# Kernel tuning notes

Hardware: AMD Instinct MI355X
Metric: run time of the kernel (lower is better)

## Reference

```python
"""Bidirectional hybrid encoder trunk: DEPTH parallel-head-group layers.

Each layer: sandwich RMSNorm around ONE mixer sub-layer in which a single combined
input projection feeds three parallel head groups (2-D neighbourhood attention,
chunked gMLP spatial gating, Conformer convolution module). Each group is
multiplied by its own SiLU gate path, the groups are concatenated and passed
through ONE output projection.

Inputs:  x (BATCH, SEQ, D_MODEL) float32 plus per-layer parameters stacked on a
         leading DEPTH axis.
Output:  (BATCH, SEQ, D_MODEL)
"""
import jax, jax.numpy as jnp
from jax import lax
import numpy as np

D_MODEL = 2048
BATCH = 4
SEQ = 2048
DEPTH = 2

GRID_W = 64
WIN_H_MAX = 8
WIN_W = 16
A_HEAD_DIM = 128
D_A = D_MODEL // 2
A_HEADS = D_A // A_HEAD_DIM
CHUNK = 128
D_B = D_MODEL // 4
B_GROUPS = 4
B_GROUP_DIM = D_B // B_GROUPS
D_C = D_MODEL // 4
CONV_W = 31
D_MIX = D_A + D_B + D_C
SPLIT_SIZES = [D_A] * 4 + [D_B] * 3 + [D_C] * 3
D_IN = sum(SPLIT_SIZES)
EPS = 1e-6


def rms_norm(x, g):
    xf = x.astype(jnp.float32)
    y = xf * lax.rsqrt(jnp.mean(xf * xf, axis=-1, keepdims=True) + EPS)
    return (y * g.astype(jnp.float32)).astype(x.dtype)


def layer_norm(x, g, b):
    xf = x.astype(jnp.float32)
    mu = jnp.mean(xf, axis=-1, keepdims=True)
    xc = xf - mu
    var = jnp.mean(xc * xc, axis=-1, keepdims=True)
    y = xc * lax.rsqrt(var + EPS) * g.astype(jnp.float32) + b.astype(jnp.float32)
    return y.astype(x.dtype)


def neighbourhood_attention(q, k, v, rpb):
    """q,k,v: (B, T, D_A); rpb: (A_HEADS, 2*WIN_H_MAX-1, 2*WIN_W-1). Returns (B, T, D_A)."""
    bsz, t, _ = q.shape
    rows = t // GRID_W
    kh = min(WIN_H_MAX, rows)

    def to_grid(z):
        return z.reshape(bsz, rows, GRID_W, A_HEADS, A_HEAD_DIM).transpose(0, 3, 1, 2, 4)

    qg = to_grid(q) * (A_HEAD_DIM ** -0.5)
    kg = to_grid(k)
    vg = to_grid(v)
    cols = np.arange(GRID_W)
    col_start = np.clip(cols - WIN_W // 2, 0, GRID_W - WIN_W)
    col_idx = col_start[:, None] + np.arange(WIN_W)[None, :]
    dc = col_idx - cols[:, None] + (WIN_W - 1)
    rpb_f = rpb.astype(jnp.float32)

    def one_row(r):
        rs = jnp.clip(r - kh // 2, 0, rows - kh)
        k_rows = lax.dynamic_slice_in_dim(kg, rs, kh, axis=2)
        v_rows = lax.dynamic_slice_in_dim(vg, rs, kh, axis=2)
        k_win = k_rows[:, :, :, col_idx, :]
        v_win = v_rows[:, :, :, col_idx, :]
        q_row = lax.dynamic_index_in_dim(qg, r, axis=2, keepdims=False)
        s = jnp.einsum('bhwd,bhiwjd->bhwij', q_row, k_win).astype(jnp.float32)
        dr = rs + jnp.arange(kh) - r + (WIN_H_MAX - 1)
        bias = rpb_f[:, dr][:, :, dc].transpose(0, 2, 1, 3)
        s = s + bias[None]
        p = jax.nn.softmax(s.reshape(bsz, A_HEADS, GRID_W, kh * WIN_W), axis=-1)
        p = p.reshape(bsz, A_HEADS, GRID_W, kh, WIN_W).astype(v.dtype)
        return jnp.einsum('bhwij,bhiwjd->bhwd', p, v_win)

    out = lax.map(one_row, jnp.arange(rows))
    return out.transpose(1, 0, 3, 2, 4).reshape(bsz, t, D_A)


def spatial_gating(u, v, ln_g, ln_b, w_s, b_s):
    """gMLP spatial gating unit over chunks of CHUNK positions. u,v: (B,T,D_B)."""
    bsz, t, _ = u.shape
    u = jax.nn.gelu(u, approximate=False)
    v = layer_norm(jax.nn.gelu(v, approximate=False), ln_g, ln_b)
    vc = v.reshape(bsz, t // CHUNK, CHUNK, B_GROUPS, B_GROUP_DIM)
    s = jnp.einsum('gts,bnsgc->bntgc', w_s, vc) + b_s.T[None, None, :, :, None]
    return u * s.reshape(bsz, t, D_B)


def conformer_conv(a, b, conv_w, conv_b, ln_g, ln_b, pw_w, pw_b):
    """GLU -> centred depthwise conv (width CONV_W) -> channel norm -> swish -> pointwise."""
    h = a * jax.nn.sigmoid(b)
    h = lax.conv_general_dilated(
        h, conv_w, window_strides=(1,), padding=[(CONV_W // 2, CONV_W // 2)],
        dimension_numbers=('NWC', 'WIO', 'NWC'), feature_group_count=D_C) + conv_b
    h = jax.nn.silu(layer_norm(h, ln_g, ln_b))
    return h @ pw_w + pw_b


def setup_inputs(seed: int = 0) -> dict:
    key = jax.random.key(seed)
    ks = jax.random.split(key, 16)
    f32 = jnp.float32
    nrm = lambda k, shape, s: jax.random.normal(k, shape, f32) * s
    return {
        'x': nrm(ks[0], (BATCH, SEQ, D_MODEL), 1.0),
        'pre_norm_g': 1.0 + nrm(ks[1], (DEPTH, D_MODEL), 0.02),
        'w_in': nrm(ks[2], (DEPTH, D_MODEL, D_IN), D_MODEL ** -0.5),
        'attn_rpb': nrm(ks[3], (DEPTH, A_HEADS, 2 * WIN_H_MAX - 1, 2 * WIN_W - 1), 0.1),
        'sgu_ln_g': 1.0 + nrm(ks[4], (DEPTH, D_B), 0.02),
        'sgu_ln_b': nrm(ks[5], (DEPTH, D_B), 0.01),
        'sgu_w': nrm(ks[6], (DEPTH, B_GROUPS, CHUNK, CHUNK), CHUNK ** -0.5),
        'sgu_b': 1.0 + nrm(ks[7], (DEPTH, B_GROUPS, CHUNK), 0.01),
        'conv_w': nrm(ks[8], (DEPTH, CONV_W, 1, D_C), CONV_W ** -0.5),
        'conv_b': nrm(ks[9], (DEPTH, D_C), 0.01),
        'conv_ln_g': 1.0 + nrm(ks[10], (DEPTH, D_C), 0.02),
        'conv_ln_b': nrm(ks[11], (DEPTH, D_C), 0.01),
        'conv_pw_w': nrm(ks[12], (DEPTH, D_C, D_C), D_C ** -0.5),
        'conv_pw_b': nrm(ks[13], (DEPTH, D_C), 0.01),
        'w_out': nrm(ks[14], (DEPTH, D_MIX, D_MODEL), D_MIX ** -0.5),
        'post_norm_g': 1.0 + nrm(ks[15], (DEPTH, D_MODEL), 0.02),
    }


def reference(x, pre_norm_g, w_in, attn_rpb, sgu_ln_g, sgu_ln_b, sgu_w, sgu_b,
              conv_w, conv_b, conv_ln_g, conv_ln_b, conv_pw_w, conv_pw_b,
              w_out, post_norm_g):
    offsets = np.cumsum(SPLIT_SIZES)[:-1].tolist()
    for l in range(DEPTH):
        h = rms_norm(x, pre_norm_g[l])
        z = h @ w_in[l]
        q, k, v, g_a, u_b, v_b, g_b, a_c, b_c, g_c = jnp.split(z, offsets, axis=-1)
        y_a = neighbourhood_attention(q, k, v, attn_rpb[l]) * jax.nn.silu(g_a)
        y_b = spatial_gating(u_b, v_b, sgu_ln_g[l], sgu_ln_b[l], sgu_w[l], sgu_b[l]) * jax.nn.silu(g_b)
        y_c = conformer_conv(a_c, b_c, conv_w[l], conv_b[l], conv_ln_g[l], conv_ln_b[l],
                             conv_pw_w[l], conv_pw_b[l]) * jax.nn.silu(g_c)
        y = jnp.concatenate([y_a, y_b, y_c], axis=-1) @ w_out[l]
        x = x + rms_norm(y, post_norm_g[l])
    return x
```

## Files before the change

### kernel.hip

```cpp
#include <hip/hip_runtime.h>
#include <hip/hip_cooperative_groups.h>
#include <cstdio>
namespace cg = cooperative_groups;

#define LAS __attribute__((address_space(3)))
typedef unsigned short bf16_t;
typedef short bf16x8 __attribute__((ext_vector_type(8)));
typedef float f32x4 __attribute__((ext_vector_type(4)));
typedef float f32x2 __attribute__((ext_vector_type(2)));
typedef unsigned u32x4 __attribute__((ext_vector_type(4)));
typedef unsigned u32x2 __attribute__((ext_vector_type(2)));

constexpr int DM = 2048, NB = 4, SEQ = 2048, MTOK = NB * SEQ, DEPTH = 2;
constexpr int DIN = 7168, DMIX = 2048;
constexpr int OFF_Q = 0, OFF_K = 1024, OFF_V = 2048, OFF_GA = 3072, OFF_UB = 4096, OFF_VB = 4608, OFF_GB = 5120, OFF_AC = 5632, OFF_BC = 6144, OFF_GC = 6656;
constexpr float EPS = 1e-6f;

constexpr size_t MiB = 1u << 20;
constexpr size_t WS_WIN = 0;
constexpr size_t WS_WOUT = 56 * MiB;
constexpr size_t WS_PW = 72 * MiB;
constexpr size_t WS_SGW = 73 * MiB;
constexpr size_t WS_SSQ = 74 * MiB;
constexpr size_t WS_CTL = 75 * MiB;
constexpr size_t CTL_BYTES = 16384;
constexpr size_t WS_H = 76 * MiB;
constexpr size_t WS_Z = 108 * MiB;
constexpr size_t WS_VT = 220 * MiB;
constexpr size_t WS_YC = 236 * MiB;
constexpr size_t WS_Y = 268 * MiB;
constexpr size_t WS_X1 = 332 * MiB;
constexpr size_t WS_END = 396 * MiB;

constexpr int LDS_BYTES = 147456;

__device__ __forceinline__ unsigned cvt_pk_bf16(float lo, float hi) { unsigned r; asm volatile("v_cvt_pk_bf16_f32 %0, %1, %2" : "=v"(r) : "v"(lo), "v"(hi)); return r; }
__device__ __forceinline__ float bf_lo(unsigned w) { return __uint_as_float(w << 16); }
__device__ __forceinline__ float bf_hi(unsigned w) { return __uint_as_float(w & 0xffff0000u); }
__device__ __forceinline__ float wave_sum(float v) {
#pragma unroll
    for (int o = 1; o < 64; o <<= 1) v += __shfl_xor(v, o);
    return v;
}
__device__ __forceinline__ float gelu_f(float v) {
    const float av = fabsf(v), t = __builtin_amdgcn_rcpf(av * 0.2316418882f + 1.0f);
    float q = t * 0.5307027145f + (-0.7265760135f); q = q * t + 0.7107068705f; q = q * t + (-0.142248368f); q = q * t + 0.127414796f; q = q * t;
    const float e = __builtin_amdgcn_exp2f((v * v) * (-0.72134752044f));
    const float m = v * (q * e);
    return v < 0.f ? m : v - m;
}
__device__ __forceinline__ float sigmoid_f(float v) { return __builtin_amdgcn_rcpf(1.0f + __expf(-v)); }
__device__ __forceinline__ float silu_f(float v) { return v * __builtin_amdgcn_rcpf(1.0f + __expf(-v)); }
#define LDS_WAIT() asm volatile("s_waitcnt lgkmcnt(0)" ::: "memory")

namespace pg8 {
constexpr int BM = 256, BK = 64, HALF = 128, HTB = HALF * BK * 2, STAGE_BYTES = 8 * HTB, NXCD = 8, WGM = 8;
__device__ __forceinline__ int lds_byte(int r, int c) { const int st = (r >> 4) * 2 + (c >> 5), rr = r & 15, cc = c & 31, ob = rr * 64 + cc * 2; return st * 1024 + (ob ^ (((ob >> 9) & 1) << 5)); }
__device__ __forceinline__ void stage_rc(int b, int& R, int& C) { const int st = b / 1024, sb = b % 1024, swz = sb ^ (((sb >> 9) & 1) << 5); R = (st >> 1) * 16 + swz / 64; C = (st & 1) * 32 + (swz % 64) / 2; }
__device__ __forceinline__ int perm32(int rho) { const int n = rho >> 4, i = rho & 15; return 8 * (i >> 2) + 4 * n + (i & 3); }

struct Unit { int pm, pn; };
struct Gemm { const bf16_t* A; const bf16_t* Bt; int M, N, K; };

struct StaticOrder {
    int nM, nN, nwg, G, c, skip_from, skip;
    __device__ void init(int M, int N, int G_, int c_, int skip_from_, int skip_) { nM = M / BM; nN = N / BM; nwg = nM * nN; G = G_; c = c_; skip_from = skip_from_; skip = skip_; }
    __device__ bool next(int i, Unit& u) const {
        const long L = (long)i * G + c; if (L >= nwg) return false;
        int wgid = (int)L; { const int q = nwg / NXCD, r = nwg % NXCD, xcd = wgid % NXCD, off = wgid / NXCD; wgid = (xcd < r ? xcd * (q + 1) : r * (q + 1) + (xcd - r) * q) + off; }
        const int nig = WGM * nN, gid = wgid / nig, fm = gid * WGM, gsz = (nM - fm) < WGM ? (nM - fm) : WGM;
        u.pm = fm + ((wgid % nig) % gsz); u.pn = (wgid % nig) / gsz;
        if (u.pn >= skip_from) u.pn += skip;
        return true;
    }
    __device__ __forceinline__ void a_ready(const Unit&) const {}
    __device__ __forceinline__ void done(const Unit&) const {}
};

struct EpiBf16 {
    static constexpr bool PERM = true;
    bf16_t* O; int ldc;
    __device__ __forceinline__ void operator()(const f32x4 (&acc)[2][2][4][2], const Unit& u, int wr, int wc, int fr, int fq) const {
        const int row0 = u.pm * BM + wr * 64 + fr; const int col0 = u.pn * BM + wc * 32 + 8 * fq;
#pragma unroll
        for (int ai = 0; ai < 2; ++ai)
#pragma unroll
            for (int m = 0; m < 4; ++m) { bf16_t* rowp = O + (size_t)(row0 + ai * HALF + m * 16) * ldc + col0;
#pragma unroll
                for (int bj = 0; bj < 2; ++bj) { const f32x4 v0 = acc[ai][bj][m][0], v1 = acc[ai][bj][m][1];
                    u32x4 w; w.x = cvt_pk_bf16(v0[0], v0[1]); w.y = cvt_pk_bf16(v0[2], v0[3]); w.z = cvt_pk_bf16(v1[0], v1[1]); w.w = cvt_pk_bf16(v1[2], v1[3]);
                    *(u32x4*)(rowp + bj * HALF) = w; } }
    }
};
struct EpiF32Ssq {
    static constexpr bool PERM = false;
    float* C; int ldc; float* ssq;
    __device__ __forceinline__ void operator()(const f32x4 (&acc)[2][2][4][2], const Unit& u, int wr, int wc, int fr, int fq) const {
        const int row0 = u.pm * BM + wr * 64 + fr, col0 = u.pn * BM + wc * 32 + 4 * fq;
#pragma unroll
        for (int ai = 0; ai < 2; ++ai)
#pragma unroll
            for (int m = 0; m < 4; ++m) { const int row = row0 + ai * HALF + m * 16; float* rowp = C + (size_t)row * ldc + col0; float s = 0.f;
#pragma unroll
                for (int bj = 0; bj < 2; ++bj)
#pragma unroll
                    for (int n = 0; n < 2; ++n) { const f32x4 v = acc[ai][bj][m][n]; *(f32x4*)(rowp + bj * HALF + n * 16) = v; s += (v[0] * v[0] + v[1] * v[1]) + (v[2] * v[2] + v[3] * v[3]); }
                s += __shfl_xor(s, 16); s += __shfl_xor(s, 32);
                if (fq == 0) ssq[(size_t)row * 32 + u.pn * 4 + wc] = s; }
    }
};

template <class Epi, class Sched>
__device__ __forceinline__ void gemm_phase(LAS unsigned char* lds, const Gemm g, const Sched& S, const Epi& E) {
    int tid = threadIdx.x; asm volatile("" : "+v"(tid));
    const int wid = __builtin_amdgcn_readfirstlane(tid >> 6), lane = tid & 63, wr = wid >> 2, wc = wid & 3, fr = lane & 15, fq = lane >> 4;
    const int K = g.K, nt = K / BK;
    unsigned voffA[2], voffB[2];
#pragma unroll
    for (int i = 0; i < 2; ++i) { int R, C; stage_rc(tid * 16 + i * 8192, R, C); const int Rb = Epi::PERM ? ((R & ~31) + perm32(R & 31)) : R;
        voffA[i] = (unsigned)(R * K + C) * 2u; voffB[i] = (unsigned)(Rb * K + C) * 2u; }
    const size_t kstep = (size_t)(BK * 2);
    const size_t hstep = (size_t)HALF * K * 2;
    const size_t tstep = 2 * hstep;
    const unsigned ldsw = (unsigned)wid * 1024u;
    const int aoff = lds_byte(wr * 64 + fr, fq * 8), boff = lds_byte(wc * 32 + fr, fq * 8);
#define PG8_SA(b, h) (((b) * 2 + (h)) * HTB)
#define PG8_SB(b, h) ((4 + (b) * 2 + (h)) * HTB)
#define PG8_STAGE(bufoff, gbase, voff) do { _Pragma("unroll") for (int _i = 0; _i < 2; ++_i) \
        __builtin_amdgcn_global_load_lds((const unsigned*)((const char*)(gbase) + (voff)[_i]), (LAS unsigned*)(lds + (bufoff) + ldsw + _i * 8192), 16, 0, 0); } while (0)
#define PG8_LDA(dst, b, h) do { _Pragma("unroll") for (int m = 0; m < 4; ++m) _Pragma("unroll") for (int k = 0; k < 2; ++k) dst[m][k] = *(const LAS bf16x8*)(lds + PG8_SA(b, h) + aoff + m * 2048 + k * 1024); } while (0)
#define PG8_LDB(dst, b, h) do { _Pragma("unroll") for (int n = 0; n < 2; ++n) _Pragma("unroll") for (int k = 0; k < 2; ++k) dst[n][k] = *(const LAS bf16x8*)(lds + PG8_SB(b, h) + boff + n * 2048 + k * 1024); } while (0)
#define PG8_MMA(ai, bj, At, Bt) do { __builtin_amdgcn_s_setprio(1); _Pragma("unroll") for (int m = 0; m < 4; ++m) _Pragma("unroll") for (int n = 0; n < 2; ++n) _Pragma("unroll") for (int k = 0; k < 2; ++k) \
        acc[ai][bj][m][n] = __builtin_amdgcn_mfma_f32_16x16x32_bf16(Bt[n][k], At[m][k], acc[ai][bj][m][n], 0, 0, 0); __builtin_amdgcn_s_setprio(0); } while (0)
#define PG8_WAIT_V(n) asm volatile("s_waitcnt vmcnt(" #n ")" ::: "memory")
#define PG8_WAIT_L(n) asm volatile("s_waitcnt lgkmcnt(" #n ")" ::: "memory")
#define PG8_BAR __builtin_amdgcn_s_barrier()
#define PG8_SCHED __builtin_amdgcn_sched_barrier(0)
    Unit cur, nxt; int ui = 0;
    if (!S.next(0, cur)) return;
    f32x4 acc[2][2][4][2];
#pragma unroll
    for (int a = 0; a < 2; ++a)
#pragma unroll
        for (int b = 0; b < 2; ++b)
#pragma unroll
            for (int m = 0; m < 4; ++m)
#pragma unroll
                for (int n = 0; n < 2; ++n) acc[a][b][m][n] = (f32x4){0.f, 0.f, 0.f, 0.f};
    bf16x8 At[4][2], B0[2][2], B1[2][2];
    const char* cA = (const char*)g.A + (size_t)cur.pm * tstep; const char* cB = (const char*)g.Bt + (size_t)cur.pn * tstep;
    S.a_ready(cur);
    PG8_STAGE(PG8_SB(0, 0), cB, voffB); PG8_STAGE(PG8_SA(0, 0), cA, voffA); PG8_STAGE(PG8_SB(0, 1), cB + hstep, voffB); PG8_STAGE(PG8_SA(0, 1), cA + hstep, voffA);
    if (wr == 1) PG8_BAR;
    PG8_WAIT_V(4); PG8_BAR;
    PG8_STAGE(PG8_SB(1, 0), cB + kstep, voffB); PG8_STAGE(PG8_SA(1, 0), cA + kstep, voffA); PG8_STAGE(PG8_SB(1, 1), cB + hstep + kstep, voffB);
    PG8_WAIT_V(6); PG8_BAR;
    for (;;) {
        const bool has_next = S.next(ui + 1, nxt);
        const char* nA = has_next ? (const char*)g.A + (size_t)nxt.pm * tstep : cA; const char* nB = has_next ? (const char*)g.Bt + (size_t)nxt.pn * tstep : cB;
        for (int t = 0; t < nt; t += 2) {
            const bool last = (t == nt - 2);
            const char* a1 = cA + (size_t)(t + 1) * kstep;
            const char* a2 = last ? nA : cA + (size_t)(t + 2) * kstep; const char* b2 = last ? nB : cB + (size_t)(t + 2) * kstep;
            const char* a3 = a2 + kstep; const char* b3 = b2 + kstep;
            if (last && has_next) S.a_ready(nxt);
            PG8_LDB(B0, 0, 0); PG8_SCHED; PG8_LDA(At, 0, 0); PG8_STAGE(PG8_SA(1, 1), a1 + hstep, voffA);
            PG8_WAIT_L(8); PG8_BAR; PG8_WAIT_L(0); PG8_MMA(0, 0, At, B0); PG8_BAR; PG8_SCHED;
            PG8_LDB(B1, 0, 1); PG8_STAGE(PG8_SB(0, 0), b2, voffB);
            PG8_BAR; PG8_WAIT_L(0); PG8_MMA(0, 1, At, B1); PG8_BAR;
            PG8_LDA(At, 0, 1); PG8_STAGE(PG8_SA(0, 0), a2, voffA);
            PG8_BAR; PG8_WAIT_L(0); PG8_MMA(1, 0, At, B0); PG8_BAR; PG8_SCHED;
            PG8_STAGE(PG8_SB(0, 1), b2 + hstep, voffB);
            PG8_WAIT_V(6); PG8_BAR; PG8_MMA(1, 1, At, B1); PG8_BAR;
            PG8_LDB(B0, 1, 0); PG8_SCHED; PG8_LDA(At, 1, 0); PG8_STAGE(PG8_SA(0, 1), a2 + hstep, voffA);
            PG8_WAIT_L(8); PG8_BAR; PG8_WAIT_L(0); PG8_MMA(0, 0, At, B0); PG8_BAR; PG8_SCHED;
            PG8_LDB(B1, 1, 1); PG8_STAGE(PG8_SB(1, 0), b3, voffB);
            PG8_BAR; PG8_WAIT_L(0); PG8_MMA(0, 1, At, B1); PG8_BAR;
            PG8_LDA(At, 1, 1); PG8_STAGE(PG8_SA(1, 0), a3, voffA);
            PG8_BAR; PG8_WAIT_L(0); PG8_MMA(1, 0, At, B0); PG8_BAR; PG8_SCHED;
            PG8_STAGE(PG8_SB(1, 1), b3 + hstep, voffB);
            PG8_WAIT_V(6); PG8_BAR; PG8_MMA(1, 1, At, B1); PG8_BAR;
        }
        E(acc, cur, wr, wc, fr, fq); S.done(cur);
        if (!has_next) break;
#pragma unroll
        for (int a = 0; a < 2; ++a)
#pragma unroll
            for (int b = 0; b < 2; ++b)
#pragma unroll
                for (int m = 0; m < 4; ++m)
#pragma unroll
                    for (int n = 0; n < 2; ++n) acc[a][b][m][n] = (f32x4){0.f, 0.f, 0.f, 0.f};
        cur = nxt; cA = nA; cB = nB; ++ui;
    }
    PG8_WAIT_V(0);
    if (wr == 0) PG8_BAR;
    PG8_BAR;
#undef PG8_SA
#undef PG8_SB
#undef PG8_STAGE
#undef PG8_LDA
#undef PG8_LDB
#undef PG8_MMA
#undef PG8_WAIT_V
#undef PG8_WAIT_L
#undef PG8_BAR
#undef PG8_SCHED
}
}

__device__ __forceinline__ void p0_transpose_item(const float* W, int K, int N, bf16_t* WT, LAS float* scr, int item, int lane) {
    const int nblk = N / 32, kb = item / nblk, nb = item % nblk, k0 = 64 * kb, n0 = 32 * nb;
#pragma unroll 8
    for (int i = 0; i < 32; ++i) { const int kk = 2 * i + (lane >> 5); scr[kk * 33 + (lane & 31)] = W[(size_t)(k0 + kk) * N + n0 + (lane & 31)]; }
    LDS_WAIT(); asm volatile("" ::: "memory");
    const int c = lane & 7;
#pragma unroll
    for (int j = 0; j < 4; ++j) { const int n = (lane >> 3) + 8 * j; const LAS float* s = scr + (8 * c) * 33 + n;
        u32x4 o; o.x = cvt_pk_bf16(s[0 * 33], s[1 * 33]); o.y = cvt_pk_bf16(s[2 * 33], s[3 * 33]); o.z = cvt_pk_bf16(s[4 * 33], s[5 * 33]); o.w = cvt_pk_bf16(s[6 * 33], s[7 * 33]);
        *(u32x4*)(WT + (size_t)(n0 + n) * K + k0 + 8 * c) = o; }
    LDS_WAIT(); asm volatile("" ::: "memory");
}

template <bool HAS_Y, bool WRITE_X, bool WRITE_H>
__device__ __forceinline__ void row_update(const float* xrow, const float* yrow, const float* ssq_row, const float* gpost, const float* gpre, float* xout, bf16_t* hout, int lane) {
    f32x4 v[8];
    const f32x4* xr = (const f32x4*)xrow + lane;
#pragma unroll
    for (int j = 0; j < 8; ++j) v[j] = xr[64 * j];
    if (HAS_Y) {
        float s = ssq_row[lane & 31];
#pragma unroll
        for (int o = 1; o < 32; o <<= 1) s += __shfl_xor(s, o);
        const float rstd = 1.0f / sqrtf(s * (1.0f / DM) + EPS);
        const f32x4* yr = (const f32x4*)yrow + lane; const f32x4* gp = (const f32x4*)gpost + lane;
#pragma unroll
        for (int j = 0; j < 8; ++j) { const f32x4 y = yr[64 * j], g = gp[64 * j]; v[j] = v[j] + (y * rstd) * g; }
    }
    if (WRITE_X) { f32x4* xo = (f32x4*)xout + lane;
#pragma unroll
        for (int j = 0; j < 8; ++j) xo[64 * j] = v[j]; }
    if (WRITE_H) {
        float s2 = 0.f;
#pragma unroll
        for (int j = 0; j < 8; ++j) s2 += (v[j][0] * v[j][0] + v[j][1] * v[j][1]) + (v[j][2] * v[j][2] + v[j][3] * v[j][3]);
        const float rstd2 = 1.0f / sqrtf(wave_sum(s2) * (1.0f / DM) + EPS);
        const f32x4* gq = (const f32x4*)gpre + lane; u32x2* ho = (u32x2*)hout + lane;
#pragma unroll
        for (int j = 0; j < 8; ++j) { const f32x4 g = gq[64 * j]; u32x2 w; w.x = cvt_pk_bf16(v[j][0] * rstd2 * g[0], v[j][1] * rstd2 * g[1]); w.y = cvt_pk_bf16(v[j][2] * rstd2 * g[2], v[j][3] * rstd2 * g[3]); ho[64 * j] = w; }
    }
}

#define SCHED_BAR() __builtin_amdgcn_sched_barrier(0)
__device__ __forceinline__ void attn_wave_item(const bf16_t* Z, const bf16_t* VT, const LAS float* rpbl, bf16_t* YC, int b, int h, int r, int j, int lane) {
    const int fr = lane & 15, fq = lane >> 4;
    const int rs = min(max(r - 4, 0), 24);
    const int kc0 = (j == 0) ? 0 : (j == 1) ? 8 : (j == 2) ? 24 : 32;
    const int w = j * 16 + fr;
    const int tokq = b * SEQ + r * 64 + w;
    const int cs = min(max(w - 8, 0), 48);
    bf16x8 qf[4];
    { const bf16_t* qp = Z + (size_t)tokq * DIN + OFF_Q + h * 128 + 8 * fq;
#pragma unroll
      for (int s = 0; s < 4; ++s) qf[s] = *(const bf16x8*)(qp + 32 * s); }
    const int kcl = 8 * (fr >> 2) + (fr & 3);
    const bf16_t* kbase = Z + (size_t)(b * SEQ + rs * 64 + kc0 + kcl) * DIN + OFF_K + h * 128 + 8 * fq;
    bf16x8 kb[2][16];
#define ATT_LOADK(buf, bt) do { _Pragma("unroll") for (int ii = 0; ii < 2; ++ii) _Pragma("unroll") for (int hf = 0; hf < 2; ++hf) _Pragma("unroll") for (int s = 0; s < 4; ++s) \
        kb[buf][(ii * 2 + hf) * 4 + s] = *(const bf16x8*)(kbase + (size_t)((2 * (bt) + ii) * 64 + 4 * hf) * DIN + 32 * s); } while (0)
    f32x4 sacc[8][2];
    ATT_LOADK(0, 0);
#pragma unroll
    for (int bt = 0; bt < 4; ++bt) {
        if (bt < 3) ATT_LOADK((bt + 1) & 1, bt + 1);
        SCHED_BAR();
#pragma unroll
        for (int ii = 0; ii < 2; ++ii)
#pragma unroll
            for (int hf = 0; hf < 2; ++hf) {
                f32x4 a = (f32x4){0.f, 0.f, 0.f, 0.f};
#pragma unroll
                for (int s = 0; s < 4; ++s) a = __builtin_amdgcn_mfma_f32_16x16x32_bf16(kb[bt & 1][(ii * 2 + hf) * 4 + s], qf[s], a, 0, 0, 0);
                sacc[2 * bt + ii][hf] = a;
            }
        SCHED_BAR();
    }
#undef ATT_LOADK
    const bf16_t* vbase = VT + (size_t)(h * 128 + fr) * MTOK + b * SEQ + rs * 64 + kc0 + 8 * fq;
    bf16x8 vb[2][16];
#define ATT_LOADV(buf, bt) do { _Pragma("unroll") for (int ii = 0; ii < 2; ++ii) _Pragma("unroll") for (int dt = 0; dt < 8; ++dt) \
        vb[buf][ii * 8 + dt] = *(const bf16x8*)(vbase + (size_t)(16 * dt) * MTOK + (2 * (bt) + ii) * 64); } while (0)
    ATT_LOADV(0, 0);
    SCHED_BAR();
    const float scale = 0.08838834764831845f;
    const LAS float* rp = rpbl + h * (15 * 31);
    float mx = -1e30f;
#pragma unroll
    for (int i = 0; i < 8; ++i) {
        const int dr = rs + i - r + 7;
#pragma unroll
        for (int hf = 0; hf < 2; ++hf)
#pragma unroll
            for (int rg = 0; rg < 4; ++rg) {
                const int kc = kc0 + 8 * fq + 4 * hf + rg;
                const bool valid = (kc >= cs) && (kc < cs + 16);
                const int dc = min(max(kc - w + 15, 0), 30);
                const float sv = sacc[i][hf][rg] * scale + rp[dr * 31 + dc];
                sacc[i][hf][rg] = valid ? sv : -1e30f;
                mx = fmaxf(mx, sacc[i][hf][rg]);
            }
    }
    mx = fmaxf(mx, __shfl_xor(mx, 16)); mx = fmaxf(mx, __shfl_xor(mx, 32));
    float sum = 0.f;
    bf16x8 pf[8];
#pragma unroll
    for (int i = 0; i < 8; ++i) {
        float pv[8];
#pragma unroll
        for (int hf = 0; hf < 2; ++hf)
#pragma unroll
            for (int rg = 0; rg < 4; ++rg) { const float sv = sacc[i][hf][rg]; const float pe = (sv > -1e29f) ? __expf(sv - mx) : 0.f; pv[hf * 4 + rg] = pe; sum += pe; }
        u32x4 pk; pk.x = cvt_pk_bf16(pv[0], pv[1]); pk.y = cvt_pk_bf16(pv[2], pv[3]); pk.z = cvt_pk_bf16(pv[4], pv[5]); pk.w = cvt_pk_bf16(pv[6], pv[7]);
        pf[i] = __builtin_bit_cast(bf16x8, pk);
    }
    sum += __shfl_xor(sum, 16); sum += __shfl_xor(sum, 32);
    const float inv = __builtin_amdgcn_rcpf(sum);
    f32x4 oacc[8];
#pragma unroll
    for (int dt = 0; dt < 8; ++dt) oacc[dt] = (f32x4){0.f, 0.f, 0.f, 0.f};
    const bf16_t* gp = Z + (size_t)tokq * DIN + OFF_GA + h * 128 + 4 * fq;
    u32x2 gwv[8];
#pragma unroll
    for (int bt = 0; bt < 4; ++bt) {
        if (bt < 3) ATT_LOADV((bt + 1) & 1, bt + 1);
        else {
#pragma unroll
            for (int dt = 0; dt < 8; ++dt) gwv[dt] = *(const u32x2*)(gp + 16 * dt);
        }
        SCHED_BAR();
#pragma unroll
        for (int ii = 0; ii < 2; ++ii)
#pragma unroll
            for (int dt = 0; dt < 8; ++dt) oacc[dt] = __builtin_amdgcn_mfma_f32_16x16x32_bf16(vb[bt & 1][ii * 8 + dt], pf[2 * bt + ii], oacc[dt], 0, 0, 0);
        SCHED_BAR();
    }
#undef ATT_LOADV
    bf16_t* op = YC + (size_t)tokq * DMIX + h * 128 + 4 * fq;
#pragma unroll
    for (int dt = 0; dt < 8; ++dt) {
        const u32x2 gw = gwv[dt];
        const float g0 = silu_f(bf_lo(gw.x)), g1 = silu_f(bf_hi(gw.x)), g2 = silu_f(bf_lo(gw.y)), g3 = silu_f(bf_hi(gw.y));
        u32x2 o; o.x = cvt_pk_bf16(oacc[dt][0] * inv * g0, oacc[dt][1] * inv * g1); o.y = cvt_pk_bf16(oacc[dt][2] * inv * g2, oacc[dt][3] * inv * g3);
        *(u32x2*)(op + 16 * dt) = o;
    }
}

constexpr int SGU_ROWB = 272;
__device__ __forceinline__ void sgu_item(LAS unsigned char* lds, const bf16_t* Z, const bf16_t* SGW, const float* ln_g, const float* ln_b, const float* b_s, bf16_t* YC, int item, int wid, int lane) {
    const int g = item & 3, bn = item >> 2;
    const int tk0 = bn * 128;
    const int fr = lane & 15, fq = lane >> 4;
    float lg[8], lb[8];
    { const f32x4* gp4 = (const f32x4*)(ln_g + 8 * lane); const f32x4* bp4 = (const f32x4*)(ln_b + 8 * lane); const f32x4 a0 = gp4[0], a1 = gp4[1], c0 = bp4[0], c1 = bp4[1];
      lg[0] = a0[0]; lg[1] = a0[1]; lg[2] = a0[2]; lg[3] = a0[3]; lg[4] = a1[0]; lg[5] = a1[1]; lg[6] = a1[2]; lg[7] = a1[3];
      lb[0] = c0[0]; lb[1] = c0[1]; lb[2] = c0[2]; lb[3] = c0[3]; lb[4] = c1[0]; lb[5] = c1[1]; lb[6] = c1[2]; lb[7] = c1[3]; }
#pragma unroll 1
    for (int hb = 0; hb < 2; ++hb) {
        u32x4 raw[8];
#pragma unroll
        for (int q = 0; q < 8; ++q) raw[q] = *(const u32x4*)(Z + (size_t)(tk0 + 16 * wid + 8 * hb + q) * DIN + OFF_VB + 8 * lane);
        SCHED_BAR();
        float x[8][8], sm[8];
#pragma unroll
        for (int q = 0; q < 8; ++q) {
            x[q][0] = bf_lo(raw[q].x); x[q][1] = bf_hi(raw[q].x); x[q][2] = bf_lo(raw[q].y); x[q][3] = bf_hi(raw[q].y); x[q][4] = bf_lo(raw[q].z); x[q][5] = bf_hi(raw[q].z); x[q][6] = bf_lo(raw[q].w); x[q][7] = bf_hi(raw[q].w);
            float a = 0.f;
#pragma unroll
            for (int e = 0; e < 8; ++e) { x[q][e] = gelu_f(x[q][e]); a += x[q][e]; }
            sm[q] = a;
        }
#pragma unroll
        for (int o = 1; o < 64; o <<= 1)
#pragma unroll
            for (int q = 0; q < 8; ++q) sm[q] += __shfl_xor(sm[q], o);
        float sq[8];
#pragma unroll
        for (int q = 0; q < 8; ++q) { const float mean = sm[q] * (1.0f / 512.0f); float a = 0.f;
#pragma unroll
            for (int e = 0; e < 8; ++e) { x[q][e] -= mean; a += x[q][e] * x[q][e]; }
            sq[q] = a; }
#pragma unroll
        for (int o = 1; o < 64; o <<= 1)
#pragma unroll
            for (int q = 0; q < 8; ++q) sq[q] += __shfl_xor(sq[q], o);
        if ((lane >> 4) == g) {
            const int cl = 8 * (lane & 15);
#pragma unroll
            for (int q = 0; q < 8; ++q) { const float rstd = 1.0f / sqrtf(sq[q] * (1.0f / 512.0f) + EPS); const int s = 16 * wid + 8 * hb + q;
#pragma unroll
                for (int e = 0; e < 8; ++e) { const float y = x[q][e] * rstd * lg[e] + lb[e]; *(LAS bf16_t*)(lds + (cl + e) * SGU_ROWB + s * 2) = (bf16_t)(cvt_pk_bf16(y, 0.f) & 0xffffu); } }
        }
    }
    const int t = 16 * wid + fr, tok = tk0 + t;
    const bf16_t* zr = Z + (size_t)tok * DIN + g * 128 + 4 * fq;
    u32x2 uwv[8], gwv[8];
#pragma unroll
    for (int ct = 0; ct < 8; ++ct) { uwv[ct] = *(const u32x2*)(zr + OFF_UB + 16 * ct); gwv[ct] = *(const u32x2*)(zr + OFF_GB + 16 * ct); }
    const float bs = b_s[g * 128 + t];
    bf16x8 wf[4];
    { const bf16_t* wp = SGW + (size_t)(g * 128 + 16 * wid + fr) * 128 + 8 * fq;
#pragma unroll
      for (int ks = 0; ks < 4; ++ks) wf[ks] = *(const bf16x8*)(wp + 32 * ks); }
    __syncthreads();
    f32x4 acc[8];
#pragma unroll
    for (int ct = 0; ct < 8; ++ct) {
        f32x4 a = (f32x4){0.f, 0.f, 0.f, 0.f};
#pragma unroll
        for (int ks = 0; ks < 4; ++ks) { const bf16x8 vf = *(const LAS bf16x8*)(lds + (16 * ct + fr) * SGU_ROWB + (32 * ks + 8 * fq) * 2); a = __builtin_amdgcn_mfma_f32_16x16x32_bf16(vf, wf[ks], a, 0, 0, 0); }
        acc[ct] = a;
    }
    bf16_t* op = YC + (size_t)tok * DMIX + 1024 + g * 128 + 4 * fq;
#pragma unroll
    for (int ct = 0; ct < 8; ++ct) {
        const u32x2 uw = uwv[ct], gw = gwv[ct];
        const float u0 = gelu_f(bf_lo(uw.x)), u1 = gelu_f(bf_hi(uw.x)), u2 = gelu_f(bf_lo(uw.y)), u3 = gelu_f(bf_hi(uw.y));
        const float g0 = silu_f(bf_lo(gw.x)), g1 = silu_f(bf_hi(gw.x)), g2 = silu_f(bf_lo(gw.y)), g3 = silu_f(bf_hi(gw.y));
        u32x2 o; o.x = cvt_pk_bf16(u0 * (acc[ct][0] + bs) * g0, u1 * (acc[ct][1] + bs) * g1); o.y = cvt_pk_bf16(u2 * (acc[ct][2] + bs) * g2, u3 * (acc[ct][3] + bs) * g3);
        *(u32x2*)(op + 16 * ct) = o;
    }
    __syncthreads();
}

constexpr int CV_G_OFF = 0, CV_G_ROWS = 62, CV_C_OFF = 63488, CV_A_ROWB = 1040;
__device__ __forceinline__ unsigned glu_pk(unsigned a, unsigned b) { return cvt_pk_bf16(bf_lo(a) * sigmoid_f(bf_lo(b)), bf_hi(a) * sigmoid_f(bf_hi(b))); }
__device__ __forceinline__ void conv_item(LAS unsigned char* lds, const bf16_t* Z, const bf16_t* PWT, const float* cw, const float* cb, const float* ln_g, const float* ln_b, const float* pwb, bf16_t* YC, int item, int tid, int wid, int lane) {
    const int b = item >> 6, t0 = (item & 63) * 32;
#define REOPAQUE() do { asm volatile("" : "+v"(tid)); lane = tid & 63; fr = lane & 15; fq = lane >> 4; } while (0)
    int fr, fq;
    REOPAQUE();
#pragma unroll 1
    for (int ps = 0; ps < 2; ++ps) {
        u32x4 av[4], bv[4]; bool ok[4];
#pragma unroll
        for (int q = 0; q < 4; ++q) {
            const int wk = tid + 512 * (4 * ps + q), tt = wk >> 6, c8 = (wk & 63) * 8, pp = t0 - 15 + tt;
            ok[q] = (tt < CV_G_ROWS) && (pp >= 0) && (pp < SEQ);
            av[q] = (u32x4){0u, 0u, 0u, 0u}; bv[q] = (u32x4){0u, 0u, 0u, 0u};
            if (ok[q]) { const bf16_t* zr = Z + (size_t)(b * SEQ + pp) * DIN + c8; av[q] = *(const u32x4*)(zr + OFF_AC); bv[q] = *(const u32x4*)(zr + OFF_BC); }
        }
        SCHED_BAR();
#pragma unroll
        for (int q = 0; q < 4; ++q) {
            const int wk = tid + 512 * (4 * ps + q), tt = wk >> 6, c8 = (wk & 63) * 8;
            u32x4 o; o.x = glu_pk(av[q].x, bv[q].x); o.y = glu_pk(av[q].y, bv[q].y); o.z = glu_pk(av[q].z, bv[q].z); o.w = glu_pk(av[q].w, bv[q].w);
            if (tt < CV_G_ROWS) *(LAS u32x4*)(lds + CV_G_OFF + tt * 1024 + c8 * 2) = o;
        }
    }
    __syncthreads();
    REOPAQUE();
    {
        const int cp = tid & 255, th = tid >> 8;
        float w0[31], w1[31];
#pragma unroll
        for (int jj = 0; jj < 31; ++jj) { const f32x2 wv = *(const f32x2*)(cw + jj * 512 + 2 * cp); w0[jj] = wv[0]; w1[jj] = wv[1]; }
        const f32x2 bias = *(const f32x2*)(cb + 2 * cp);
        float a0[16], a1[16];
#pragma unroll
        for (int o = 0; o < 16; ++o) { a0[o] = bias[0]; a1[o] = bias[1]; }
#pragma unroll
        for (int tl = 0; tl < 46; ++tl) {
            const unsigned gv = *(const LAS unsigned*)(lds + CV_G_OFF + (16 * th + tl) * 1024 + cp * 4);
            const float h0 = bf_lo(gv), h1 = bf_hi(gv);
#pragma unroll
            for (int o = 0; o < 16; ++o) { const int jj = tl - o; if (jj >= 0 && jj <= 30) { a0[o] += h0 * w0[jj]; a1[o] += h1 * w1[jj]; } }
        }
#pragma unroll
        for (int o = 0; o < 16; ++o) *(LAS f32x2*)(lds + CV_C_OFF + (16 * th + o) * 2048 + cp * 8) = (f32x2){a0[o], a1[o]};
    }
    __syncthreads();
    REOPAQUE();
    const bf16_t* pw = PWT + (size_t)(64 * wid + fr) * 512 + 8 * fq;
    bf16x8 pfb[2][4];
#pragma unroll
    for (int nt = 0; nt < 4; ++nt) pfb[0][nt] = *(const bf16x8*)(pw + (size_t)(16 * nt) * 512);
    {
        const f32x4 g0 = *(const f32x4*)(ln_g + 8 * lane), g1 = *(const f32x4*)(ln_g + 8 * lane + 4), b0 = *(const f32x4*)(ln_b + 8 * lane), b1 = *(const f32x4*)(ln_b + 8 * lane + 4);
        f32x4 x0[4], x1[4]; float sm[4], sq[4];
#pragma unroll
        for (int q = 0; q < 4; ++q) { const int t = 4 * wid + q;
            x0[q] = *(const LAS f32x4*)(lds + CV_C_OFF + t * 2048 + lane * 32); x1[q] = *(const LAS f32x4*)(lds + CV_C_OFF + t * 2048 + lane * 32 + 16);
            sm[q] = (x0[q][0] + x0[q][1]) + (x0[q][2] + x0[q][3]) + (x1[q][0] + x1[q][1]) + (x1[q][2] + x1[q][3]); }
#pragma unroll
        for (int o = 1; o < 64; o <<= 1)
#pragma unroll
            for (int q = 0; q < 4; ++q) sm[q] += __shfl_xor(sm[q], o);
#pragma unroll
        for (int q = 0; q < 4; ++q) { const float mean = sm[q] * (1.0f / 512.0f); x0[q] = x0[q] - mean; x1[q] = x1[q] - mean;
            sq[q] = (x0[q][0] * x0[q][0] + x0[q][1] * x0[q][1]) + (x0[q][2] * x0[q][2] + x0[q][3] * x0[q][3]) + (x1[q][0] * x1[q][0] + x1[q][1] * x1[q][1]) + (x1[q][2] * x1[q][2] + x1[q][3] * x1[q][3]); }
#pragma unroll
        for (int o = 1; o < 64; o <<= 1)
#pragma unroll
            for (int q = 0; q < 4; ++q) sq[q] += __shfl_xor(sq[q], o);
#pragma unroll
        for (int q = 0; q < 4; ++q) { const int t = 4 * wid + q;
            const float rstd = 1.0f / sqrtf(sq[q] * (1.0f / 512.0f) + EPS);
            const f32x4 y0 = x0[q] * rstd * g0 + b0, y1 = x1[q] * rstd * g1 + b1;
            u32x4 o; o.x = cvt_pk_bf16(silu_f(y0[0]), silu_f(y0[1])); o.y = cvt_pk_bf16(silu_f(y0[2]), silu_f(y0[3])); o.z = cvt_pk_bf16(silu_f(y1[0]), silu_f(y1[1])); o.w = cvt_pk_bf16(silu_f(y1[2]), silu_f(y1[3]));
            *(LAS u32x4*)(lds + t * CV_A_ROWB + lane * 16) = o; }
    }
    __syncthreads();
    {
        f32x4 acc[4][2];
#pragma unroll
        for (int nt = 0; nt < 4; ++nt) { acc[nt][0] = (f32x4){0.f, 0.f, 0.f, 0.f}; acc[nt][1] = (f32x4){0.f, 0.f, 0.f, 0.f}; }
#pragma unroll
        for (int ks = 0; ks < 16; ++ks) {
            if (ks < 15) {
#pragma unroll
                for (int nt = 0; nt < 4; ++nt) pfb[(ks + 1) & 1][nt] = *(const bf16x8*)(pw + (size_t)(16 * nt) * 512 + 32 * (ks + 1));
            }
            SCHED_BAR();
            bf16x8 af[2];
#pragma unroll
            for (int tt = 0; tt < 2; ++tt) af[tt] = *(const LAS bf16x8*)(lds + (16 * tt + fr) * CV_A_ROWB + (32 * ks + 8 * fq) * 2);
#pragma unroll
            for (int nt = 0; nt < 4; ++nt) {
                acc[nt][0] = __builtin_amdgcn_mfma_f32_16x16x32_bf16(pfb[ks & 1][nt], af[0], acc[nt][0], 0, 0, 0);
                acc[nt][1] = __builtin_amdgcn_mfma_f32_16x16x32_bf16(pfb[ks & 1][nt], af[1], acc[nt][1], 0, 0, 0); }
            SCHED_BAR();
        }
        REOPAQUE();
        u32x2 gwv[2][4]; f32x4 pbv[4];
#pragma unroll
        for (int nt = 0; nt < 4; ++nt) { const int n4 = 64 * wid + 16 * nt + 4 * fq; pbv[nt] = *(const f32x4*)(pwb + n4);
#pragma unroll
            for (int tt = 0; tt < 2; ++tt) gwv[tt][nt] = *(const u32x2*)(Z + (size_t)(b * SEQ + t0 + 16 * tt + fr) * DIN + OFF_GC + n4); }
        SCHED_BAR();
#pragma unroll
        for (int tt = 0; tt < 2; ++tt) {
            const int tok = b * SEQ + t0 + 16 * tt + fr;
#pragma unroll
            for (int nt = 0; nt < 4; ++nt) {
                const int n4 = 64 * wid + 16 * nt + 4 * fq;
                const f32x4 pb = pbv[nt]; const u32x2 gw = gwv[tt][nt];
                const float g0 = silu_f(bf_lo(gw.x)), g1 = silu_f(bf_hi(gw.x)), g2 = silu_f(bf_lo(gw.y)), g3 = silu_f(bf_hi(gw.y));
                u32x2 o; o.x = cvt_pk_bf16((acc[nt][tt][0] + pb[0]) * g0, (acc[nt][tt][1] + pb[1]) * g1); o.y = cvt_pk_bf16((acc[nt][tt][2] + pb[2]) * g2, (acc[nt][tt][3] + pb[3]) * g3);
                *(u32x2*)(YC + (size_t)tok * DMIX + 1536 + n4) = o;
            }
        }
    }
    __syncthreads();
#undef REOPAQUE
}

#define XB_TMO      128
#define XB_XCNT(j)  (256  + 64 * (j))
#define XB_XSUB(j)  (1280 + 64 * (j))
#define XB_XGEN(j)  (2304 + 64 * (j))
#define XB_TOP      3328
#define XB_TOPGEN   3392
#define XCD_BAR_WORDS 3456
#define XB_SPIN_CAP (1u << 18)

__device__ __forceinline__ unsigned xb_ld(unsigned* p)              { return __hip_atomic_load(p, __ATOMIC_RELAXED, __HIP_MEMORY_SCOPE_AGENT); }
__device__ __forceinline__ unsigned xb_add(unsigned* p, unsigned v) { return __hip_atomic_fetch_add(p, v, __ATOMIC_RELAXED, __HIP_MEMORY_SCOPE_AGENT); }
__device__ __forceinline__ unsigned xb_xcc_id() { return (unsigned)__builtin_amdgcn_s_getreg((3 << 11) | 20) & 0xFu; }
#define XB_SPIN(cond, bar) do { unsigned _sp = 0; while (cond) { __builtin_amdgcn_s_sleep(1); \
    if ((++_sp & 255u) == 0u) { if (xb_ld(&(bar)[XB_TMO])) break; if (_sp > XB_SPIN_CAP) { atomicAdd(&(bar)[XB_TMO], 1u); break; } } } } while (0)

struct XcdBarrier {
    unsigned* bar; unsigned x;
    volatile LAS unsigned* st;
};

__device__ __forceinline__ XcdBarrier xcd_barrier_post(unsigned* bar, volatile LAS unsigned* st) {
    XcdBarrier b; b.bar = bar; b.x = xb_xcc_id(); b.st = st;
    if (threadIdx.x == 0) (void)xb_add(&bar[XB_XCNT(b.x)], 1u);
    return b;
}
__device__ __forceinline__ void xcd_barrier_complete(unsigned* bar, unsigned x, unsigned& nloc, unsigned& nx) {
    const unsigned G = gridDim.x * gridDim.y * gridDim.z;
    unsigned sum, cnt, mine, sp = 0u;
    for (;;) {
        sum = 0u; cnt = 0u; mine = 0u;
#pragma unroll
        for (unsigned j = 0; j < 16; ++j) { const unsigned c = xb_ld(&bar[XB_XCNT(j)]); sum += c; cnt += (c > 0u) ? 1u : 0u; mine = (j == x) ? c : mine; }
        if (sum == G) break;
        __builtin_amdgcn_s_sleep(1);
        if ((++sp & 255u) == 0u) { if (xb_ld(&bar[XB_TMO])) break; if (sp > XB_SPIN_CAP) { atomicAdd(&bar[XB_TMO], 1u); break; } }
    }
    nloc = mine > 0u ? mine : 1u; nx = cnt > 0u ? cnt : 1u;
}

__device__ __forceinline__ void xcd_barrier(const XcdBarrier& b) {
    asm volatile("s_waitcnt vmcnt(0)" ::: "memory");
    __syncthreads();
    if (threadIdx.x == 0) {
        unsigned* bar = b.bar;
        __builtin_amdgcn_s_waitcnt(0);
        unsigned nloc = b.st[0], nx = b.st[1];
        if (nloc == 0u) { xcd_barrier_complete(bar, b.x, nloc, nx); b.st[0] = nloc; b.st[1] = nx; }
        const unsigned old = xb_add(&bar[XB_XSUB(b.x)], 1u);
        const unsigned gen = old / nloc;
        if (old + 1u == (gen + 1u) * nloc) {
            __builtin_amdgcn_fence(__ATOMIC_RELEASE, "agent");
            asm volatile("s_waitcnt vmcnt(0)" ::: "memory");
            const unsigned og = xb_add(&bar[XB_TOP], 1u);
            const unsigned tg = og / nx;
            if (og + 1u == (tg + 1u) * nx) xb_add(&bar[XB_TOPGEN], 1u);
            else XB_SPIN(xb_ld(&bar[XB_TOPGEN]) == tg, bar);
            __builtin_amdgcn_fence(__ATOMIC_ACQUIRE, "agent");
            xb_add(&bar[XB_XGEN(b.x)], 1u);
            asm volatile("s_waitcnt vmcnt(0)" ::: "memory");
        } else {
            XB_SPIN(xb_ld(&bar[XB_XGEN(b.x)]) == gen, bar);
            __builtin_amdgcn_fence(__ATOMIC_ACQUIRE, "agent");
            asm volatile("s_waitcnt vmcnt(0)" ::: "memory");
        }
    }
    __syncthreads();
}

struct Params { const float* in[16]; float* out; unsigned char* ws; unsigned long long use_cg; };

__global__ void __launch_bounds__(512, 2) fwd_megakernel(Params p) {
    extern __shared__ __attribute__((aligned(16))) unsigned char lds_raw[];
    cg::grid_group grid = cg::this_grid();
    LAS unsigned char* lds = (LAS unsigned char*)lds_raw;
    const int G = gridDim.x, bx = blockIdx.x, NGW = G * 8;
    { volatile LAS unsigned* misc = (volatile LAS unsigned*)(lds + 131072); if (threadIdx.x < 64) misc[threadIdx.x] = 0u; }
    __syncthreads();
    XcdBarrier bar = xcd_barrier_post((unsigned*)(p.ws + WS_CTL), (volatile LAS unsigned*)(lds + 131072));
#define GRID_BAR() do { if (p.use_cg) grid.sync(); else xcd_barrier(bar); } while (0)
#define FRESH_IDS() int tid = threadIdx.x; asm volatile("" : "+v"(tid)); const int lane = tid & 63, wid = __builtin_amdgcn_readfirstlane(tid >> 6); const int gw = bx * 8 + wid; (void)gw; (void)lane
    unsigned char* ws = p.ws;
    const float* x = p.in[0]; const float* pre_g = p.in[1]; const float* w_in = p.in[2]; const float* rpb = p.in[3];
    const float* sgu_ln_g = p.in[4]; const float* sgu_ln_b = p.in[5]; const float* sgu_w = p.in[6]; const float* sgu_b = p.in[7];
    const float* conv_w = p.in[8]; const float* conv_b = p.in[9]; const float* conv_ln_g = p.in[10]; const float* conv_ln_b = p.in[11];
    const float* conv_pw_w = p.in[12]; const float* conv_pw_b = p.in[13]; const float* w_out = p.in[14]; const float* post_g = p.in[15];
    bf16_t* WinT = (bf16_t*)(ws + WS_WIN); bf16_t* WoutT = (bf16_t*)(ws + WS_WOUT); bf16_t* PwT = (bf16_t*)(ws + WS_PW); bf16_t* SgW = (bf16_t*)(ws + WS_SGW);
    float* SSQ = (float*)(ws + WS_SSQ); bf16_t* H = (bf16_t*)(ws + WS_H); bf16_t* Z = (bf16_t*)(ws + WS_Z); bf16_t* VT = (bf16_t*)(ws + WS_VT);
    bf16_t* YC = (bf16_t*)(ws + WS_YC); float* Y = (float*)(ws + WS_Y); float* X1 = (float*)(ws + WS_X1);

    {
        FRESH_IDS();
        LAS float* scr = (LAS float*)(lds + wid * 16384);
        constexpr int I_IN = (DM / 64) * (DIN / 32), I_OUT = (DMIX / 64) * (DM / 32), I_PW = (512 / 64) * (512 / 32);
        constexpr int NITEMS = 2 * (I_IN + I_OUT + I_PW);
        for (int it = gw; it < NITEMS; it += NGW) {
            int r = it;
            if (r < 2 * I_IN) { const int l = r / I_IN; p0_transpose_item(w_in + (size_t)l * DM * DIN, DM, DIN, WinT + (size_t)l * DIN * DM, scr, r % I_IN, lane); continue; } r -= 2 * I_IN;
            if (r < 2 * I_OUT) { const int l = r / I_OUT; p0_transpose_item(w_out + (size_t)l * DMIX * DM, DMIX, DM, WoutT + (size_t)l * DM * DMIX, scr, r % I_OUT, lane); continue; } r -= 2 * I_OUT;
            { const int l = r / I_PW; p0_transpose_item(conv_pw_w + (size_t)l * 512 * 512, 512, 512, PwT + (size_t)l * 512 * 512, scr, r % I_PW, lane); }
        }
        for (int i = gw * 64 + lane; i < 2 * 4 * 128 * 128 / 2; i += NGW * 64) { const f32x2 v = *(const f32x2*)(sgu_w + 2 * (size_t)i); ((unsigned*)SgW)[i] = cvt_pk_bf16(v[0], v[1]); }
        for (int m = gw; m < MTOK; m += NGW) row_update<false, false, true>(x + (size_t)m * DM, nullptr, nullptr, nullptr, pre_g, nullptr, H + (size_t)m * DM, lane);
    }
    GRID_BAR();

#pragma unroll 1
    for (int l = 0; l < DEPTH; ++l) {
        const float* xin = (l == 0) ? x : X1;
        float* xout = (l == DEPTH - 1) ? p.out : X1;
        {
            const bf16_t* W = WinT + (size_t)l * DIN * DM;
            { pg8::Gemm g{H, W, MTOK, DIN - 1024, DM}; pg8::StaticOrder S; S.init(MTOK, DIN - 1024, G, bx, 8, 4); pg8::EpiBf16 E{Z, DIN};
              pg8::gemm_phase<pg8::EpiBf16, pg8::StaticOrder>(lds, g, S, E); }
            { pg8::Gemm g{W + (size_t)OFF_V * DM, H, 1024, MTOK, DM}; pg8::StaticOrder S; S.init(1024, MTOK, G, bx, 1 << 30, 0); pg8::EpiBf16 E{VT, MTOK};
              pg8::gemm_phase<pg8::EpiBf16, pg8::StaticOrder>(lds, g, S, E); }
        }
        GRID_BAR();
        {
            { FRESH_IDS();
            for (int it = bx; it < 256; it += G)
                conv_item(lds, Z, PwT + (size_t)l * 512 * 512, conv_w + (size_t)l * 31 * 512, conv_b + l * 512, conv_ln_g + l * 512, conv_ln_b + l * 512, conv_pw_b + l * 512, YC, it, tid, wid, lane); }
            { FRESH_IDS();
            for (int it = bx; it < 256; it += G)
                sgu_item(lds, Z, SgW + (size_t)l * 4 * 128 * 128, sgu_ln_g + l * 512, sgu_ln_b + l * 512, sgu_b + l * 512, YC, it, wid, lane); }
            { FRESH_IDS();
            LAS float* rpbl = (LAS float*)lds;
            for (int i = tid; i < 8 * 15 * 31; i += 512) rpbl[i] = rpb[(size_t)l * 8 * 15 * 31 + i];
            __syncthreads();
            for (int wi = gw; wi < NB * 8 * 32 * 4; wi += NGW) {
                const int j = wi & 3, r = (wi >> 2) & 31, h = (wi >> 7) & 7, b = wi >> 10;
                attn_wave_item(Z, VT, rpbl, YC, b, h, r, j, lane);
            } }
        }
        GRID_BAR();
        {
            pg8::Gemm g{YC, WoutT + (size_t)l * DM * DMIX, MTOK, DM, DMIX}; pg8::StaticOrder S; S.init(MTOK, DM, G, bx, 1 << 30, 0); pg8::EpiF32Ssq E{Y, DM, SSQ};
            pg8::gemm_phase<pg8::EpiF32Ssq, pg8::StaticOrder>(lds, g, S, E);
        }
        GRID_BAR();
        if (l == 0) {
            FRESH_IDS();
            for (int m = gw; m < MTOK; m += NGW)
                row_update<true, true, true>(xin + (size_t)m * DM, Y + (size_t)m * DM, SSQ + (size_t)m * 32, post_g + l * DM, pre_g + (l + 1) * DM, xout + (size_t)m * DM, H + (size_t)m * DM, lane);
            GRID_BAR();
        } else {
            FRESH_IDS();
            for (int m = gw; m < MTOK; m += NGW)
                row_update<true, true, false>(xin + (size_t)m * DM, Y + (size_t)m * DM, SSQ + (size_t)m * 32, post_g + l * DM, nullptr, xout + (size_t)m * DM, nullptr, lane);
        }
    }
}

extern "C" void kernel_launch(void* const* d_in, const int* in_sizes, int n_in, void* d_out, int out_size, void* d_ws, size_t ws_size, hipStream_t stream) {
    static int grid_blocks = 0;
    if (grid_blocks == 0) {
        if (n_in != 16 || ws_size < WS_END) { fprintf(stderr, "kernel_launch: unexpected n_in %d / ws_size %zu\n", n_in, ws_size); grid_blocks = -1; return; }
        int dev = 0, cus = 0, per_cu = 0;
        hipGetDevice(&dev);
        hipDeviceGetAttribute(&cus, hipDeviceAttributeMultiprocessorCount, dev);
        if (hipFuncSetAttribute((const void*)fwd_megakernel, hipFuncAttributeMaxDynamicSharedMemorySize, LDS_BYTES) != hipSuccess) fprintf(stderr, "kernel_launch: hipFuncSetAttribute failed\n");
        if (hipOccupancyMaxActiveBlocksPerMultiprocessor(&per_cu, (const void*)fwd_megakernel, 512, LDS_BYTES) != hipSuccess || per_cu < 1) { fprintf(stderr, "kernel_launch: occupancy query says %d\n", per_cu); per_cu = 1; }
        (void)hipGetLastError();
        grid_blocks = cus * 1;
    }
    if (grid_blocks < 0) return;
    if (hipMemsetAsync((char*)d_ws + WS_CTL, 0, CTL_BYTES, stream) != hipSuccess) { fprintf(stderr, "kernel_launch: memset failed\n"); return; }
    Params p{};
    for (int i = 0; i < 16; ++i) p.in[i] = (const float*)d_in[i];
    p.out = (float*)d_out; p.ws = (unsigned char*)d_ws;
    void* args[] = {&p};
    hipError_t e = hipLaunchCooperativeKernel((const void*)fwd_megakernel, dim3(grid_blocks), dim3(512), args, LDS_BYTES, stream);
    if (e != hipSuccess) fprintf(stderr, "cooperative launch failed: %s (grid %d)\n", hipGetErrorString(e), grid_blocks);
}
```

Measured before the change: 1.026 ms.

## Defer w_out and layer-1 w_in weight conversion into layer-0 GEMM phase

The prologue now transposes and converts only layer-0 w_in and the small pointwise weights. Conversion of both w_out layers and layer-1 w_in moves into layer 0's first GEMM phase, done by blocks at index 128 and above, so it can overlap with GEMM work and shorten the serial prologue. The transpose loads and the rpb staging loads are also batched into registers before the LDS stores, so more global loads are in flight at once. The cost is load imbalance in the GEMM phase, because some blocks take on extra conversion work before their VT GEMM tiles, plus higher register pressure.

```diff
diff --git a/kernel.hip b/kernel.hip
--- a/kernel.hip
+++ b/kernel.hip
@@ -211,8 +211,11 @@
 
 __device__ __forceinline__ void p0_transpose_item(const float* W, int K, int N, bf16_t* WT, LAS float* scr, int item, int lane) {
     const int nblk = N / 32, kb = item / nblk, nb = item % nblk, k0 = 64 * kb, n0 = 32 * nb;
-#pragma unroll 8
-    for (int i = 0; i < 32; ++i) { const int kk = 2 * i + (lane >> 5); scr[kk * 33 + (lane & 31)] = W[(size_t)(k0 + kk) * N + n0 + (lane & 31)]; }
+    float tv[32];
+#pragma unroll
+    for (int i = 0; i < 32; ++i) { const int kk = 2 * i + (lane >> 5); tv[i] = W[(size_t)(k0 + kk) * N + n0 + (lane & 31)]; }
+#pragma unroll
+    for (int i = 0; i < 32; ++i) { const int kk = 2 * i + (lane >> 5); scr[kk * 33 + (lane & 31)] = tv[i]; }
     LDS_WAIT(); asm volatile("" ::: "memory");
     const int c = lane & 7;
 #pragma unroll
@@ -646,12 +649,11 @@
     {
         FRESH_IDS();
         LAS float* scr = (LAS float*)(lds + wid * 16384);
-        constexpr int I_IN = (DM / 64) * (DIN / 32), I_OUT = (DMIX / 64) * (DM / 32), I_PW = (512 / 64) * (512 / 32);
-        constexpr int NITEMS = 2 * (I_IN + I_OUT + I_PW);
+        constexpr int I_IN = (DM / 64) * (DIN / 32), I_PW = (512 / 64) * (512 / 32);
+        constexpr int NITEMS = I_IN + 2 * I_PW;
         for (int it = gw; it < NITEMS; it += NGW) {
             int r = it;
-            if (r < 2 * I_IN) { const int l = r / I_IN; p0_transpose_item(w_in + (size_t)l * DM * DIN, DM, DIN, WinT + (size_t)l * DIN * DM, scr, r % I_IN, lane); continue; } r -= 2 * I_IN;
-            if (r < 2 * I_OUT) { const int l = r / I_OUT; p0_transpose_item(w_out + (size_t)l * DMIX * DM, DMIX, DM, WoutT + (size_t)l * DM * DMIX, scr, r % I_OUT, lane); continue; } r -= 2 * I_OUT;
+            if (r < I_IN) { p0_transpose_item(w_in, DM, DIN, WinT, scr, r, lane); continue; } r -= I_IN;
             { const int l = r / I_PW; p0_transpose_item(conv_pw_w + (size_t)l * 512 * 512, 512, 512, PwT + (size_t)l * 512 * 512, scr, r % I_PW, lane); }
         }
         for (int i = gw * 64 + lane; i < 2 * 4 * 128 * 128 / 2; i += NGW * 64) { const f32x2 v = *(const f32x2*)(sgu_w + 2 * (size_t)i); ((unsigned*)SgW)[i] = cvt_pk_bf16(v[0], v[1]); }
@@ -667,6 +669,19 @@
             const bf16_t* W = WinT + (size_t)l * DIN * DM;
             { pg8::Gemm g{H, W, MTOK, DIN - 1024, DM}; pg8::StaticOrder S; S.init(MTOK, DIN - 1024, G, bx, 8, 4); pg8::EpiBf16 E{Z, DIN};
               pg8::gemm_phase<pg8::EpiBf16, pg8::StaticOrder>(lds, g, S, E); }
+            const int cvt_first = (G > 128) ? 128 : 0;
+            if (l == 0 && bx >= cvt_first) {
+                FRESH_IDS();
+                LAS float* scr = (LAS float*)(lds + wid * 16384);
+                constexpr int I_IN = (DM / 64) * (DIN / 32), I_OUT = (DMIX / 64) * (DM / 32);
+                const int gw2 = (bx - cvt_first) * 8 + wid, NGW2 = (G - cvt_first) * 8;
+                for (int it = gw2; it < I_IN + 2 * I_OUT; it += NGW2) {
+                    int r = it;
+                    if (r < I_OUT) { p0_transpose_item(w_out, DMIX, DM, WoutT, scr, r, lane); continue; } r -= I_OUT;
+                    if (r < I_IN) { p0_transpose_item(w_in + (size_t)DM * DIN, DM, DIN, WinT + (size_t)DIN * DM, scr, r, lane); continue; } r -= I_IN;
+                    p0_transpose_item(w_out + (size_t)DMIX * DM, DMIX, DM, WoutT + (size_t)DM * DMIX, scr, r, lane);
+                }
+            }
             { pg8::Gemm g{W + (size_t)OFF_V * DM, H, 1024, MTOK, DM}; pg8::StaticOrder S; S.init(1024, MTOK, G, bx, 1 << 30, 0); pg8::EpiBf16 E{VT, MTOK};
               pg8::gemm_phase<pg8::EpiBf16, pg8::StaticOrder>(lds, g, S, E); }
         }
@@ -680,7 +695,11 @@
                 sgu_item(lds, Z, SgW + (size_t)l * 4 * 128 * 128, sgu_ln_g + l * 512, sgu_ln_b + l * 512, sgu_b + l * 512, YC, it, wid, lane); }
             { FRESH_IDS();
             LAS float* rpbl = (LAS float*)lds;
-            for (int i = tid; i < 8 * 15 * 31; i += 512) rpbl[i] = rpb[(size_t)l * 8 * 15 * 31 + i];
+            { float rv[8];
+#pragma unroll
+              for (int k = 0; k < 8; ++k) { const int i = tid + 512 * k; rv[k] = (i < 8 * 15 * 31) ? rpb[(size_t)l * 8 * 15 * 31 + i] : 0.f; }
+#pragma unroll
+              for (int k = 0; k < 8; ++k) { const int i = tid + 512 * k; if (i < 8 * 15 * 31) rpbl[i] = rv[k]; } }
             __syncthreads();
             for (int wi = gw; wi < NB * 8 * 32 * 4; wi += NGW) {
                 const int j = wi & 3, r = (wi >> 2) & 31, h = (wi >> 7) & 7, b = wi >> 10;
```

After: 996.4 us. 1.03x faster.
